# Performance work log

Hardware: AMD Instinct MI355X
Metric: run time of the kernel (lower is better)

## Reference

```python
import math
import jax
import jax.numpy as jnp
from jax import lax

D_MODEL = 1024
BATCH = 16
SEQ = 2048
DEPTH = 4
DEC_BATCH = 128
DEC_SEQ = 8
PAST_LEN = 8192
PAGE_SIZE = 128

N_MIXERS = 3
N_RWKV = (DEPTH + 2) // 3
N_MLA = (DEPTH + 1) // 3
N_MAMBA = DEPTH // 3

RW_HEAD = 64
RW_HEADS = D_MODEL // RW_HEAD
RW_DECAY_LORA = 64
RW_AAA_LORA = 64
RW_MV_LORA = 32
RW_GATE_LORA = 160
RW_LNX_EPS = 64e-5

MLA_HEADS = 16
MLA_Q_LORA = 512
MLA_KV_LORA = 256
MLA_NOPE = 64
MLA_ROPE = 32
MLA_V = 64
MLA_SCALE = 1.0 / math.sqrt(MLA_NOPE + MLA_ROPE)
ROPE_THETA = 10000.0
Q_BLOCK = 128

MB_INNER = 2 * D_MODEL
MB_HEAD = 64
MB_HEADS = MB_INNER // MB_HEAD
MB_GROUPS = 4
MB_STATE = 128
MB_CONV = 4
MB_CONV_DIM = MB_INNER + 2 * MB_GROUPS * MB_STATE
MB_IN_DIM = MB_INNER + MB_CONV_DIM + MB_HEADS
MB_CHUNK = 128

FFN_HIDDEN = 4 * D_MODEL
NORM_EPS = 1e-6
F32 = jnp.float32


def rmsnorm(x, g):
    xf = x.astype(F32)
    y = xf * lax.rsqrt(jnp.mean(xf * xf, axis=-1, keepdims=True) + NORM_EPS)
    return (y * g.astype(F32)).astype(x.dtype)


def rope(x, pos):
    half = MLA_ROPE // 2
    inv = ROPE_THETA ** (-jnp.arange(half, dtype=F32) / half)
    ang = pos.astype(F32)[:, None] * inv[None, :]
    shape = (pos.shape[0],) + (1,) * (x.ndim - 3) + (half,)
    cos = jnp.cos(ang).reshape(shape).astype(x.dtype)
    sin = jnp.sin(ang).reshape(shape).astype(x.dtype)
    x1, x2 = x[..., :half], x[..., half:]
    return jnp.concatenate([x1 * cos - x2 * sin, x2 * cos + x1 * sin], axis=-1)


def sqrelu_ffn(x, w1, w2):
    return jnp.square(jax.nn.relu(x @ w1)) @ w2


def _wkv_step(S, inp):
    r_t, w_t, k_t, v_t, a_t, b_t = inp
    sa = jnp.einsum('bhij,bhj->bhi', S, a_t)
    S = S * w_t[:, :, None, :] + sa[..., None] * b_t[:, :, None, :] + v_t[..., None] * k_t[:, :, None, :]
    return S, jnp.einsum('bhij,bhj->bhi', S, r_t)


def rwkv_mix(x, shift, wkv, v_first, vres, mu, w_rkv, w0, w1, w2, a0, a1, a2,
             g1, g2, k_k, k_a, r_k, lnx_w, lnx_b, w_o):
    b, t, c = x.shape
    hd = (b, t, RW_HEADS, RW_HEAD)
    x_prev = jnp.concatenate([shift[:, None].astype(x.dtype), x[:, :-1]], axis=1)
    xm = x[None] + (x_prev - x)[None] * mu[:, None, None, :]
    rkv = jnp.einsum('pbtc,pcd->pbtd', xm[:3], w_rkv)
    r, k, v = rkv[0], rkv[1], rkv[2]
    w_log = -jax.nn.softplus(-(w0 + jnp.tanh(xm[3] @ w1) @ w2)) - 0.5
    decay = jnp.exp(-jnp.exp(w_log.astype(F32)))
    if vres is None:
        v_first = v
    else:
        v0, v1, v2 = vres
        v = v + (v_first - v) * jax.nn.sigmoid(v0 + (xm[2] @ v1) @ v2)
    a = jax.nn.sigmoid(a0 + (xm[4] @ a1) @ a2)
    g = jax.nn.sigmoid(xm[5] @ g1) @ g2
    kk = (k * k_k).reshape(hd).astype(F32)
    kk = kk / jnp.maximum(jnp.linalg.norm(kk, axis=-1, keepdims=True), 1e-12)
    k = k * (1.0 + (a - 1.0) * k_a)
    rh, kh, vh, ah = [z.reshape(hd).astype(F32) for z in (r, k, v, a)]
    seq = tuple(jnp.moveaxis(z, 1, 0) for z in (rh, decay.reshape(hd), kh, vh, -kk, kk * ah))
    S, y = lax.scan(_wkv_step, wkv.astype(F32), seq)
    y = jnp.moveaxis(y, 0, 1)
    mean = jnp.mean(y, axis=-1, keepdims=True)
    var = jnp.mean(jnp.square(y - mean), axis=-1, keepdims=True)
    y = (y - mean) * lax.rsqrt(var + RW_LNX_EPS) * lnx_w.reshape(RW_HEADS, RW_HEAD) \
        + lnx_b.reshape(RW_HEADS, RW_HEAD)
    y = y + jnp.sum(rh * kh * r_k, axis=-1, keepdims=True) * vh
    out = (y.reshape(b, t, c).astype(x.dtype) * g) @ w_o
    return out, S, x[:, -1], v_first


def mla_project(x, pos, w_in, q_norm, kv_norm, w_uq, qn_norm, qr_norm, kr_norm):
    h = x @ w_in
    q_a = h[..., :MLA_Q_LORA]
    c_raw = h[..., MLA_Q_LORA:MLA_Q_LORA + MLA_KV_LORA]
    kp_raw = h[..., MLA_Q_LORA + MLA_KV_LORA:]
    q = jnp.einsum('btl,lhd->bthd', rmsnorm(q_a, q_norm), w_uq)
    q_nope = rmsnorm(q[..., :MLA_NOPE], qn_norm)
    q_pe = rope(rmsnorm(q[..., MLA_NOPE:], qr_norm), pos)
    c = rmsnorm(c_raw, kv_norm)
    k_pe = rope(rmsnorm(kp_raw, kr_norm), pos)
    return q_nope, q_pe, c, k_pe


def mla_keys(c, w_uk, kn_norm):
    return rmsnorm(jnp.einsum('...r,rhd->...hd', c, w_uk), kn_norm)


def mla_attend(q_nope, q_pe, k_nope, k_pe, c, mask, w_uv):
    s = jnp.einsum('bqhd,bkhd->bhqk', q_nope, k_nope) + jnp.einsum('bqhd,bkd->bhqk', q_pe, k_pe)
    s = jnp.where(mask, s.astype(F32) * MLA_SCALE, -jnp.inf)
    p = jax.nn.softmax(s, axis=-1).astype(c.dtype)
    o_lat = jnp.einsum('bhqk,bkr->bqhr', p, c)
    return jnp.einsum('bqhr,rhd->bqhd', o_lat, w_uv)


def mla_prompt(x, w_in, q_norm, kv_norm, w_uq, w_uk, w_uv, qn_norm, qr_norm, kn_norm, kr_norm, w_o):
    b, t, _ = x.shape
    pos = jnp.arange(t)
    qn, qp, c, kp = mla_project(x, pos, w_in, q_norm, kv_norm, w_uq, qn_norm, qr_norm, kr_norm)
    kn = mla_keys(c, w_uk, kn_norm)
    nb = t // Q_BLOCK
    qn_b = jnp.swapaxes(qn.reshape(b, nb, Q_BLOCK, MLA_HEADS, MLA_NOPE), 0, 1)
    qp_b = jnp.swapaxes(qp.reshape(b, nb, Q_BLOCK, MLA_HEADS, MLA_ROPE), 0, 1)
    kpos = jnp.arange(t)

    def block(args):
        qn_i, qp_i, i = args
        qpos = i * Q_BLOCK + jnp.arange(Q_BLOCK)
        return mla_attend(qn_i, qp_i, kn, kp, c, kpos[None, :] <= qpos[:, None], w_uv)

    o = lax.map(block, (qn_b, qp_b, jnp.arange(nb)))
    o = jnp.swapaxes(o, 0, 1).reshape(b, t, MLA_HEADS * MLA_V)
    return o @ w_o, c, kp


def mla_sample(x, pool_c, pool_kp, page_table, w_in, q_norm, kv_norm, w_uq, w_uk, w_uv,
               qn_norm, qr_norm, kn_norm, kr_norm, w_o):
    b, t, _ = x.shape
    pos = PAST_LEN + jnp.arange(t)
    qn, qp, c, kp = mla_project(x, pos, w_in, q_norm, kv_norm, w_uq, qn_norm, qr_norm, kr_norm)
    n_past = page_table.shape[1] * PAGE_SIZE
    mask = jnp.concatenate([jnp.ones((t, n_past), bool), jnp.tril(jnp.ones((t, t), bool))], axis=1)

    def one_seq(args):
        pt, qn_s, qp_s, c_s, kp_s = args
        c_all = jnp.concatenate([pool_c[pt].reshape(n_past, MLA_KV_LORA), c_s.astype(pool_c.dtype)], axis=0)
        kp_all = jnp.concatenate([pool_kp[pt].reshape(n_past, MLA_ROPE), kp_s.astype(pool_kp.dtype)], axis=0)
        kn_all = mla_keys(c_all, w_uk, kn_norm)
        return mla_attend(qn_s[None], qp_s[None], kn_all[None], kp_all[None], c_all[None], mask, w_uv)[0]

    o = lax.map(one_seq, (page_table, qn, qp, c, kp))
    return o.reshape(b, t, MLA_HEADS * MLA_V) @ w_o, c, kp


def ssd_scan(xh, dt, A, Bm, Cm, h0, chunk):
    b, t = xh.shape[0], xh.shape[1]
    nc = t // chunk
    r = MB_HEADS // MB_GROUPS

    def to_chunks(z):
        return jnp.moveaxis(z.reshape((b, nc, chunk) + z.shape[2:]), 1, 0)

    xc = to_chunks(xh.astype(F32).reshape(b, t, MB_GROUPS, r, MB_HEAD))
    dtc = to_chunks(dt.astype(F32).reshape(b, t, MB_GROUPS, r))
    Bc = to_chunks(Bm.astype(F32))
    Cc = to_chunks(Cm.astype(F32))
    a_gr = A.reshape(MB_GROUPS, r)
    causal = jnp.tril(jnp.ones((chunk, chunk), bool))[None, :, :, None, None]

    def step(h, inp):
        x_q, dt_q, b_q, c_q = inp
        acum = jnp.cumsum(dt_q * a_gr, axis=1)
        seg = acum[:, :, None] - acum[:, None, :]
        lmat = jnp.exp(jnp.where(causal, seg, -jnp.inf))
        xdt = x_q * dt_q[..., None]
        cb = jnp.einsum('bign,bjgn->bijg', c_q, b_q)
        y = jnp.einsum('bijgr,bjgrp->bigrp', cb[..., None] * lmat, xdt)
        y = y + jnp.einsum('bign,bgrpn->bigrp', c_q, h) * jnp.exp(acum)[..., None]
        to_end = jnp.exp(acum[:, -1:] - acum)
        h = h * jnp.exp(acum[:, -1])[..., None, None] \
            + jnp.einsum('bjgn,bjgrp->bgrpn', b_q, xdt * to_end[..., None])
        return h, y

    h, ys = lax.scan(step, h0.astype(F32).reshape(b, MB_GROUPS, r, MB_HEAD, MB_STATE), (xc, dtc, Bc, Cc))
    y = jnp.moveaxis(ys, 0, 1).reshape(b, t, MB_HEADS, MB_HEAD)
    return y, h.reshape(b, MB_HEADS, MB_HEAD, MB_STATE)


def mamba_mix(x, conv_state, ssm_state, w_in, conv_w, conv_b, dt_bias, a_log, d_skip, norm_w, w_o):
    b, t, _ = x.shape
    zxbcdt = x @ w_in
    z = zxbcdt[..., :MB_INNER]
    xbc = zxbcdt[..., MB_INNER:MB_INNER + MB_CONV_DIM]
    dt_raw = zxbcdt[..., MB_INNER + MB_CONV_DIM:]
    xpad = jnp.concatenate([conv_state.astype(xbc.dtype), xbc], axis=1)
    conv = conv_b + sum(xpad[:, j:j + t] * conv_w[j] for j in range(MB_CONV))
    xbc = jax.nn.silu(conv)
    new_conv = xpad[:, t:]
    gn = MB_GROUPS * MB_STATE
    xs = xbc[..., :MB_INNER].reshape(b, t, MB_HEADS, MB_HEAD)
    Bm = xbc[..., MB_INNER:MB_INNER + gn].reshape(b, t, MB_GROUPS, MB_STATE)
    Cm = xbc[..., MB_INNER + gn:].reshape(b, t, MB_GROUPS, MB_STATE)
# ... rest of the reference not shown
```

## Files before the change

kernel.hip:

```cpp
#include <hip/hip_runtime.h>
#include <cstdio>
#include <math.h>
#include <stdint.h>
#include <stddef.h>
#ifdef CPU_EMU
#define DEV inline
#else
#define DEV __device__ __forceinline__
#endif

namespace cfg {
#ifdef CFG_SMALL
constexpr int D = 128, BATCH = 2, SEQ = 32, DEPTH = 4, DB = 3, DS = 8, PAST = 64, PAGE = 16;
constexpr int RW_DL = 16, RW_AL = 16, RW_VL = 8, RW_GL = 24;
constexpr int MH = 2, QL = 64, KVL = 32;
constexpr int MB_GROUPS = 2;
#else
constexpr int D = 1024, BATCH = 16, SEQ = 2048, DEPTH = 4, DB = 128, DS = 8, PAST = 8192, PAGE = 128;
constexpr int RW_DL = 64, RW_AL = 64, RW_VL = 32, RW_GL = 160;
constexpr int MH = 16, QL = 512, KVL = 256;
constexpr int MB_GROUPS = 4;
#endif
constexpr int N_RWKV = (DEPTH + 2) / 3, N_MLA = (DEPTH + 1) / 3, N_MAMBA = DEPTH / 3;
constexpr int RH = 64, RHEADS = D / RH;
// ... 1919 lines not shown
                    r_ = bf2f(in[q].r); const float k0_ = bf2f(in[q].k); v_ = bf2f(in[q].v);
                    e_ = 0.6065306597126334f * fsigmoid(p_w0 + bf2f(*(const LDSP bf16_t*)(lds + RC_LUO + 0 * 4608 + tl * RC_RS + lane * 2)));
                    if (j == 0) fr.vf[(size_t)(m0 + tg) * D + ch] = v_; else v_ = v_ + (in[q].vf - v_) * fsigmoid(p_v0 + bf2f(*(const LDSP bf16_t*)(lds + RC_LUO + 3 * 4608 + tl * RC_RS + lane * 2)));
                    const float as_ = fsigmoid(p_a0 + bf2f(*(const LDSP bf16_t*)(lds + RC_LUO + 1 * 4608 + tl * RC_RS + lane * 2))); float kk_ = k0_ * p_kk;
                    k2_ = k0_ * (1.0f + (as_ - 1.0f) * p_ka);
                    float n_ = red16(kk_ * kk_), e1_ = red16(r_ * k2_ * p_rk);
                    n_ = (rdl(n_, 0) + rdl(n_, 16)) + (rdl(n_, 32) + rdl(n_, 48)); bon_ = (rdl(e1_, 0) + rdl(e1_, 16)) + (rdl(e1_, 32) + rdl(e1_, 48));
                    kk_ *= __builtin_amdgcn_rcpf(fmaxf(__builtin_amdgcn_sqrtf(n_), 1e-12f));
                    a_ = -kk_; b_ = kk_ * as_; g_ = bf2f(*(const LDSP bf16_t*)(lds + RC_LUO + 2 * 4608 + tl * RC_RS + lane * 2));
                }
                q_r[q] = r_; q_k[q] = k2_; q_a[q] = a_; q_b[q] = b_; q_e[q] = e_;
                Ef[tl * 64 + lane] = e_;
                rc_st16(lds + vvo + tl * RC_RS + lane * 2, v_); rc_st16(lds + ggo + tl * RC_RS + lane * 2, g_);
                if (lane == 0) BON[bno + tl] = bon_;
            }
            if (n + 1 < nch) RC_LOADIN(n + 1);
            if (w < 4) {
#pragma unroll
                for (int r = 0; r < 16; ++r) rc_st16(lds + RC_SB + (32 * ib + rc_row(r, h5)) * RC_RS + (32 * jb + l31) * 2, ST[r]);
            }
            __syncthreads();
            { float run = 0.f, base = 0.f;
#pragma unroll
              for (int s = 0; s < 32; ++s) { const float ev = Ef[s * 64 + lane]; if (s == 4 * w) base = run; run += ev; }
              const float cumL = run; float cum = base;
#pragma unroll
              for (int q = 0; q < 4; ++q) { const int tl = 4 * w + q; const float cprev = cum; cum += q_e[q];
                  const float gam = __expf(-cum), gamp = __expf(-cprev), ginv = __expf(cum), glr = __expf(cum - cumL);
                  rc_st16(lds + RC_AT + tl * RC_RS + lane * 2, q_a[q] * gamp); rc_st16(lds + RC_RT + tl * RC_RS + lane * 2, q_r[q] * gam);
                  rc_st16(lds + RC_BB + tl * RC_RS + lane * 2, q_b[q] * ginv); rc_st16(lds + RC_KB + tl * RC_RS + lane * 2, q_k[q] * ginv);
                  rc_st16(lds + RC_BH + tl * RC_RS + lane * 2, q_b[q] * glr); rc_st16(lds + RC_KH + tl * RC_RS + lane * 2, q_k[q] * glr); }
              if (w == 0) GL[lane] = __expf(-cumL); }
            __syncthreads();
            f32x16_t R1;
#pragma unroll
            for (int r = 0; r < 16; ++r) R1[r] = 0.f;
            { int ln = lane; asm volatile("" : "+v"(ln)); const int a31 = ln & 31, a5 = ln >> 5;
              if (w < 4) {
                  const int aoff = (w == 0) ? RC_BB : ((w < 2) ? RC_AT : RC_RT), boff = (w == 0) ? RC_AT : ((w & 1) ? RC_KB : RC_BB);
#pragma unroll
                  for (int ks = 0; ks < 4; ++ks) R1 = MFMA32(rc_nat(lds + aoff, RC_RS, a31, 16 * ks + 8 * a5), rc_nat(lds + boff, RC_RS, a31, 16 * ks + 8 * a5), R1);
#pragma unroll
                  for (int r = 0; r < 16; ++r) { const int rr = rc_row(r, a5), cc = a31;
                      if (w == 0) NAB[rr * 32 + cc] = (rr < cc) ? R1[r] : 0.f;
                      else { const bool keep = (w < 2) ? (cc < rr) : (cc <= rr); rc_st16(lds + (w == 1 ? RC_NAK : (w == 2 ? RC_MRB : RC_MRK)) + rr * RC_NS + cc * 2, keep ? R1[r] : 0.f); } }
              } else {
                  const int aoff = (w < 6) ? RC_AT : RC_RT, ibk = w & 1;
#pragma unroll
                  for (int ks = 0; ks < 4; ++ks) R1 = MFMA32(rc_nat(lds + aoff, RC_RS, a31, 16 * ks + 8 * a5), rc_nat(lds + RC_SB, RC_RS, 32 * ibk + a31, 16 * ks + 8 * a5), R1);
              } }
            __syncthreads();
            if (w == 4 || w == 5) { int ln = lane; asm volatile("" : "+v"(ln)); const int a31 = ln & 31, a5 = ln >> 5, ibk = w & 1;
#pragma unroll
                for (int ks = 0; ks < 2; ++ks) R1 = MFMA32(rc_nat(lds + RC_NAK, RC_NS, a31, 16 * ks + 8 * a5), ss_trfrag(lds + vvo, RC_RS, 16 * ks, 32 * ibk, ln), R1);
#pragma unroll
                for (int r = 0; r < 16; ++r) Ef[rc_row(r, a5) * 64 + 32 * ibk + a31] = R1[r]; }
            __syncthreads();
            if (w > 0 && n > 0) { for (int tl = w - 1; tl < 32; tl += 7) RC_EPI_TOKEN(n - 1, tl); }
            if (w == 0) { float acc[32];
#pragma unroll
                for (int t = 0; t < 32; ++t) acc[t] = Ef[t * 64 + lane];
                RcSub<0>::run(acc, NAB, lds, lane); }
            __syncthreads();
            { int ln = lane; asm volatile("" : "+v"(ln)); const int a31 = ln & 31, a5 = ln >> 5;
              if (w >= 6) { const int ibk = w & 1;
#pragma unroll
                  for (int ks = 0; ks < 2; ++ks) { R1 = MFMA32(rc_nat(lds + RC_MRB, RC_NS, a31, 16 * ks + 8 * a5), ss_trfrag(lds + RC_UT, RC_RS, 16 * ks, 32 * ibk, ln), R1);
                                                   R1 = MFMA32(rc_nat(lds + RC_MRK, RC_NS, a31, 16 * ks + 8 * a5), ss_trfrag(lds + vvo, RC_RS, 16 * ks, 32 * ibk, ln), R1); }
#pragma unroll
                  for (int r = 0; r < 16; ++r) YB[rc_row(r, a5) * 64 + 32 * ibk + a31] = R1[r];
              } else if (w < 4) { const float gl = GL[32 * jb + a31];
#pragma unroll
                  for (int r = 0; r < 16; ++r) ST[r] *= gl;
#pragma unroll
                  for (int ks = 0; ks < 2; ++ks) { ST = MFMA32(ss_trfrag(lds + RC_UT, RC_RS, 16 * ks, 32 * ib, ln), ss_trfrag(lds + RC_BH, RC_RS, 16 * ks, 32 * jb, ln), ST);
                                                   ST = MFMA32(ss_trfrag(lds + vvo, RC_RS, 16 * ks, 32 * ib, ln), ss_trfrag(lds + RC_KH, RC_RS, 16 * ks, 32 * jb, ln), ST); } } }
            __syncthreads();
        }
        { const int nl = nch - 1, tnl = T - nl * 32 < 32 ? T - nl * 32 : 32; for (int tl = w; tl < tnl; tl += 8) RC_EPI_TOKEN(nl, tl); }
#undef RC_EPI_TOKEN
#undef RC_LOADIN
        if (w < 4) { float* so = (sq < BATCH ? c.out + O_WKVP + (((size_t)j * BATCH + sq) * RHEADS + h) * RH * RH : c.out + O_WKVS + (((size_t)j * DB + (sq - BATCH)) * RHEADS + h) * RH * RH);
#pragma unroll
            for (int r = 0; r < 16; ++r) so[(size_t)(32 * ib + rc_row(r, h5)) * RH + 32 * jb + l31] = ST[r]; }
    }
}
template <int ACT, bool ACC>
__device__ __forceinline__ void gemm_dev(const float* __restrict__ A, int lda, const float* __restrict__ B, int ldb, float* C, int ldc, int M, int N, int K, unsigned short (*As)[40], unsigned short (*Bs)[40]) {
    const int tid = threadIdx.x, wave = tid >> 6, lane = tid & 63, wr = wave >> 1, wc = wave & 1, fr = lane & 15, fq = lane >> 4;
    const int ntn = (N + 127) / 128, ntm = (M + 127) / 128;
    for (int tile = blockIdx.x; tile < ntm * ntn; tile += gridDim.x) {
        const int bm = (tile / ntn) * 128, bn = (tile % ntn) * 128;
        f32x4_t acc[2][4];
#pragma unroll
        for (int i = 0; i < 2; ++i)
#pragma unroll
            for (int j = 0; j < 4; ++j) acc[i][j] = (f32x4_t){0.f, 0.f, 0.f, 0.f};
        for (int k0 = 0; k0 < K; k0 += 32) {
#pragma unroll
            for (int it = 0; it < 2; ++it) {
                const int idx = tid + it * 512, row = idx >> 3, c4 = idx & 7, gm = bm + row;
                float4 v = make_float4(0.f, 0.f, 0.f, 0.f);
                if (gm < M) v = *(const float4*)(A + (size_t)gm * lda + k0 + c4 * 4);
                uint2 w; w.x = (unsigned)f2bf(v.x) | ((unsigned)f2bf(v.y) << 16); w.y = (unsigned)f2bf(v.z) | ((unsigned)f2bf(v.w) << 16);
                *(uint2*)&As[row][c4 * 4] = w;
            }
#pragma unroll
            for (int it = 0; it < 2; ++it) {
                const int idx = tid + it * 512, kr = idx >> 5, n4 = idx & 31, gn = bn + n4 * 4;
                float4 v = make_float4(0.f, 0.f, 0.f, 0.f);
                if (gn < N) v = *(const float4*)(B + (size_t)(k0 + kr) * ldb + gn);
                Bs[n4 * 4 + 0][kr] = f2bf(v.x); Bs[n4 * 4 + 1][kr] = f2bf(v.y); Bs[n4 * 4 + 2][kr] = f2bf(v.z); Bs[n4 * 4 + 3][kr] = f2bf(v.w);
            }
            __syncthreads();
            bf16x8_t a[2], b[4];
#pragma unroll
            for (int i = 0; i < 2; ++i) a[i] = *(const bf16x8_t*)&As[wr * 32 + i * 16 + fr][fq * 8];
#pragma unroll
            for (int j = 0; j < 4; ++j) b[j] = *(const bf16x8_t*)&Bs[wc * 64 + j * 16 + fr][fq * 8];
#pragma unroll
            for (int i = 0; i < 2; ++i)
#pragma unroll
                for (int j = 0; j < 4; ++j) acc[i][j] = __builtin_amdgcn_mfma_f32_16x16x32_bf16(a[i], b[j], acc[i][j], 0, 0, 0);
            __syncthreads();
        }
#pragma unroll
        for (int i = 0; i < 2; ++i)
#pragma unroll
            for (int j = 0; j < 4; ++j)
#pragma unroll
                for (int e = 0; e < 4; ++e) {
                    const int row = bm + wr * 32 + i * 16 + fq * 4 + e, col = bn + wc * 64 + j * 16 + fr;
                    if (row < M && col < N) {
                        float v = acc[i][j][e];
                        if (ACT == 1) v = tanhf(v); else if (ACT == 2) v = 1.0f / (1.0f + expf(-v)); else if (ACT == 3) v = v > 0.f ? v * v : 0.f;
                        float* cp = C + (size_t)row * ldc + col; *cp = ACC ? *cp + v : v;
                    }
                }
    }
}

#define MRUN(ph, l) do { ph(c, l, gtid, gsz); xcd_barrier(bar); } while (0)
#define MGEMM(ACT, ACC, A, lda, B, ldb, C, ldc, M, N, K) do { gemm_dev<ACT, ACC>(A, lda, B, ldb, C, ldc, M, N, K, As, Bs); xcd_barrier(bar); } while (0)
#define KS_FFN 16
#define KS_1K 4
#define KS_MB 8
#ifndef ACC_KSPLIT
#define ACC_KSPLIT 1
#endif
#ifndef FFN_DOWN_KSPLIT
#define FFN_DOWN_KSPLIT 1
#endif
#define GBAR() xcd_barrier(bar)
#ifndef PROBE_DUP
#define PROBE_DUP 0
#endif
#define DUP(bit, ...) do { __VA_ARGS__; if (PROBE_DUP & (1 << (bit))) { GBAR(); __VA_ARGS__; } } while (0)
#define GTID_NOW() ((size_t)blockIdx.x * 512 + tid_now())
#define GSZ_NOW() ((size_t)gridDim.x * 512)
#define GW_NOW() ((int)(blockIdx.x * 8 + (tid_now() >> 6)))
#define NGW_NOW() ((int)(gridDim.x * 8))
#define LANE_NOW() ((int)(tid_now() & 63))
#undef MRUN
#undef MGEMM
#define MRUN(ph, l) do { ph(c, l, GTID_NOW(), GSZ_NOW()); xcd_barrier(bar); } while (0)
#define MGEMM(ACT, ACC, A, lda, B, ldb, C, ldc, M, N, K) do { gemm_dev<ACT, ACC>(A, lda, B, ldb, C, ldc, M, N, K, (unsigned short (*)[40])dynlds, (unsigned short (*)[40])(dynlds + 128 * 40 * 2)); xcd_barrier(bar); } while (0)
extern __shared__ __attribute__((aligned(16))) unsigned char dynlds[];

struct MegaArgs { Ctx c; Fast f; FastMla fm; FastRw fr; FastMb fb; unsigned* bar; };
constexpr int LDS_STAGE = 0, LDS_XB = 163840 - 64, LDS_BYTES = 163840;
static_assert(SD_END <= LDS_XB && SS_END <= LDS_XB && RC_END <= LDS_XB, "LDS map");

template <int L>
__device__ __forceinline__ void layer_mix_naive(const Ctx& c, const XcdBarrier& bar) {
    using namespace cfg;
    constexpr int l = L, kind = L % 3, j = L / 3;
    MRUN(ph_norm_mix, l);
    if constexpr (kind == 0) {
        MRUN(ph_rw_mix, l);
        const float* W = c.in[I_WRKV] + (size_t)j * 3 * D * D;
        MGEMM(0, false, c.xm[0], D, W, D, c.r, D, MTOT, D, D);
        MGEMM(0, false, c.xm[1], D, W + (size_t)D * D, D, c.k, D, MTOT, D, D);
        MGEMM(0, false, c.xm[2], D, W + (size_t)2 * D * D, D, c.v, D, MTOT, D, D);
        MGEMM(1, false, c.xm[3], D, c.in[I_W1] + (size_t)j * D * RW_DL, RW_DL, c.hw, RW_DL, MTOT, RW_DL, D);
        MGEMM(0, false, c.hw, RW_DL, c.in[I_W2] + (size_t)j * RW_DL * D, D, c.wpre, D, MTOT, D, RW_DL);
        MGEMM(0, false, c.xm[4], D, c.in[I_A1] + (size_t)j * D * RW_AL, RW_AL, c.ha, RW_AL, MTOT, RW_AL, D);
        MGEMM(0, false, c.ha, RW_AL, c.in[I_A2] + (size_t)j * RW_AL * D, D, c.apre, D, MTOT, D, RW_AL);
        if constexpr (j > 0) {
            MGEMM(0, false, c.xm[2], D, c.in[I_V1] + (size_t)(j - 1) * D * RW_VL, RW_VL, c.hv, RW_VL, MTOT, RW_VL, D);
            MGEMM(0, false, c.hv, RW_VL, c.in[I_V2] + (size_t)(j - 1) * RW_VL * D, D, c.vpre, D, MTOT, D, RW_VL);
        }
        MGEMM(2, false, c.xm[5], D, c.in[I_G1] + (size_t)j * D * RW_GL, RW_GL, c.hg, RW_GL, MTOT, RW_GL, D);
        MGEMM(0, false, c.hg, RW_GL, c.in[I_G2] + (size_t)j * RW_GL * D, D, c.g, D, MTOT, D, RW_GL);
        MRUN(ph_rw_prep, l); MRUN(ph_rw_scan, l); MRUN(ph_rw_post, l);
        MGEMM(0, true, c.yo, D, c.in[I_RWO] + (size_t)j * D * D, D, c.x, D, MTOT, D, D);
    } else if constexpr (kind == 1) {
        MGEMM(0, false, c.xn, D, c.in[I_MWIN] + (size_t)j * D * MLA_IN, MLA_IN, c.mh, MLA_IN, MTOT, MLA_IN, D);
        MRUN(ph_mla_norm1, l);
        MGEMM(0, false, c.qan, QL, c.in[I_WUQ] + (size_t)j * QL * MH * QD, MH * QD, c.q, MH * QD, MTOT, MH * QD, QL);
        MGEMM(0, false, c.c, KVL, c.in[I_WUK] + (size_t)j * KVL * MH * NOPE, MH * NOPE, c.knr, MH * NOPE, MTOT, MH * NOPE, KVL);
        MGEMM(0, false, c.c, KVL, c.in[I_WUV] + (size_t)j * KVL * MH * VD, MH * VD, c.vv, MH * VD, MTOT, MH * VD, KVL);
        MRUN(ph_mla_norm2, l); MRUN(ph_mla_attn_prompt, l); MRUN(ph_mla_score_sample, l); MRUN(ph_mla_softmax_sample, l); MRUN(ph_mla_pv_sample, l); MRUN(ph_mla_out_sample, l);
        MGEMM(0, true, c.ao, MH * VD, c.in[I_MWO] + (size_t)j * MH * VD * D, D, c.x, D, MTOT, D, MH * VD);
    } else {
        MGEMM(0, false, c.xn, D, c.in[I_BWIN] + (size_t)j * D * MB_IN, MB_IN, c.zx, MB_IN, MTOT, MB_IN, D);
        MRUN(ph_mb_conv, l); MRUN(ph_mb_dt, l); MRUN(ph_mb_scan, l); MRUN(ph_mb_gate, l);
        MGEMM(0, true, c.yzn, MB_INNER, c.in[I_BWO] + (size_t)j * MB_INNER * D, D, c.x, D, MTOT, D, MB_INNER);
    }
}


template <int L>
__device__ __forceinline__ void layer_rwkv_fast(const Ctx& c, const Fast& f, const FastRw& fr, const XcdBarrier& bar, LDSP unsigned char* lds) {
    using namespace cfg;
    constexpr int l = L, j = L / 3;
    if (L > 0) { fold_sample_rows(c.x, f.slab, KS_FFN, GW_NOW(), NGW_NOW(), LANE_NOW()); GBAR(); }
    DUP(9, rw_mix_fast(c, fr, l, GW_NOW(), NGW_NOW(), LANE_NOW(), L == 0 ? c.in[I_XP] : nullptr));
    GBAR();
    DUP(7, { pg8::Order<RwSel> S; S.init(MP / 256, MS / 256, 16, D, 1, gridDim.x, blockIdx.x);
      pg8::gemm_phase(lds, pg8::Gemm{fr.xm, fr.wrkvt + (size_t)j * 4096 * D, D, D, (size_t)MTOT * D}, S, EpiRwkv{fr.rkv, fr.hb}); });
    GBAR();
    DUP(2, rw_scan_chunked<j>(c, fr, lds));
    GBAR();
    { pg8::Order<> S; S.init(MP / 256, MS / 256, 4, D, KS_1K, gridDim.x, blockIdx.x);
      pg8::gemm_phase(lds, pg8::Gemm{fr.yo, fr.wot + (size_t)j * D * D, D, D, 0}, S, pg8::EpiAccF32{c.x, D, f.slab, MP / 256, MS / 256, KS_1K, L == 0 ? c.in[I_XP] : nullptr}); }
    if (PROBE_DUP & (1 << 26)) { GBAR(); pg8::Order<> S; S.init(MP / 256, MS / 256, 4, D, KS_1K, gridDim.x, blockIdx.x);
      pg8::gemm_phase(lds, pg8::Gemm{fr.yo, fr.wot + (size_t)j * D * D, D, D, 0}, S, pg8::EpiAccF32{c.hmid, D, f.slab + (size_t)16 * 16 * 65536, MP / 256, MS / 256, KS_1K}); }
    GBAR();
}

__device__ __forceinline__ void layer_mamba_fast(const Ctx& c, const Fast& f, const FastMb& fb, const XcdBarrier& bar, LDSP unsigned char* lds) {
    using namespace cfg;
    constexpr int l = 2, j = 0;
    norm_rows_bf16(c.x, c.in[I_NMIX] + l * D, f.xnb, f.slab, KS_FFN, GW_NOW(), NGW_NOW(), LANE_NOW());
    GBAR();
    DUP(8, { pg8::Order<> S; S.init(MP / 256, MS / 256, 21, D, 1, gridDim.x, blockIdx.x);
      pg8::gemm_phase(lds, pg8::Gemm{f.xnb, fb.wbint, D, D, 0}, S, EpiMamba{fb.zb, fb.xbcr, fb.dtraw}); });
    GBAR();
    DUP(12, mb_conv_fast(c, fb, l, GTID_NOW(), GSZ_NOW(), false));
    GBAR();
    DUP(6, mb_ssd_prompt(c, fb, l, lds); mb_scan_sample(c, fb, l));
    GBAR();
    DUP(13, mb_gate_fast(c, fb, fb.y, l, GW_NOW(), NGW_NOW(), LANE_NOW()));
    GBAR();
    { pg8::Order<> S; S.init(MP / 256, MS / 256, 4, MB_INNER, KS_MB, gridDim.x, blockIdx.x);
      pg8::gemm_phase(lds, pg8::Gemm{fb.yzn, fb.wbot, MB_INNER, MB_INNER, 0}, S, pg8::EpiAccF32{c.x, D, f.slab, MP / 256, MS / 256, KS_MB}); }
    if (PROBE_DUP & (1 << 28)) { GBAR(); pg8::Order<> S; S.init(MP / 256, MS / 256, 4, MB_INNER, KS_MB, gridDim.x, blockIdx.x);
      pg8::gemm_phase(lds, pg8::Gemm{fb.yzn, fb.wbot, MB_INNER, MB_INNER, 0}, S, pg8::EpiAccF32{c.hmid, D, f.slab + (size_t)16 * 16 * 65536, MP / 256, MS / 256, KS_MB}); }
    GBAR();
}

__device__ __forceinline__ void layer_mla_fast(const Ctx& c, const Fast& f, const FastMla& fm, const XcdBarrier& bar, LDSP unsigned char* lds) {
    using namespace cfg;
    constexpr int l = 1, j = 0;
    norm_rows_bf16(c.x, c.in[I_NMIX] + l * D, f.xnb, f.slab, KS_FFN, GW_NOW(), NGW_NOW(), LANE_NOW());
    GBAR();
    DUP(27, { pg8::Order<> S; S.init(MP / 256, MS / 256, 4, D, 1, gridDim.x, blockIdx.x);
      pg8::gemm_phase(lds, pg8::Gemm{f.xnb, fm.wint, D, D, 0}, S, pg8::EpiF32{fm.mh, 1024, 1024}); });
    GBAR();
    DUP(14, mla_norm1_fast(c, fm, j, GW_NOW(), NGW_NOW(), LANE_NOW()));
    GBAR();
    DUP(27, { pg8::Order<> S; S.init(MP / 256, MS / 256, (MH * QD) / 256, QL, 1, gridDim.x, blockIdx.x);
      pg8::gemm_phase(lds, pg8::Gemm{fm.qan, fm.wuqt, QL, QL, 0}, S, pg8::EpiBf16<0>{fm.qraw, MH * QD}); }
    { pg8::Order<> S; S.init(MP / 256, MS / 256, 4, KVL, 1, gridDim.x, blockIdx.x);
      pg8::gemm_phase(lds, pg8::Gemm{fm.cb, fm.wukvt, KVL, KVL, 0}, S, pg8::EpiBf16<0>{fm.kvraw, 2048}); }
    { pg8::Order<> S; S.init(4, 0, MTOT / 256, KVL, 1, gridDim.x, blockIdx.x);
      pg8::gemm_phase(lds, pg8::Gemm{fm.wukvt + (size_t)1024 * KVL, fm.cb, KVL, KVL, 0}, S, pg8::EpiBf16<0>{fm.vT, MTOT}); });
    GBAR();
    DUP(15, mla_norm2_fast(c, fm, j, GW_NOW(), NGW_NOW(), LANE_NOW()));
    { const unsigned t_ = (unsigned)GTID_NOW(); if (t_ < 96) *(pg8::u32x4*)(fm.qs + (size_t)MS * 1536 + t_ * 8) = (pg8::u32x4){0u, 0u, 0u, 0u}; }
    GBAR();
    DUP(5, attn_prompt_fast(fm.qf, fm.knb, fm.kpb, fm.vT, fm.aob, lds));
    __syncthreads();
    DUP(4, mla_sample_decode(c, fm, fm.qs, fm.opart, fm.lpart, j, lds));
    GBAR();
    DUP(16, mla_sample_combine(c, fm, fm.opart, fm.lpart, j, lds));
    GBAR();
    { pg8::Order<> S; S.init(MP / 256, MS / 256, 4, D, KS_1K, gridDim.x, blockIdx.x);
      pg8::gemm_phase(lds, pg8::Gemm{fm.aob, fm.wot, D, D, 0}, S, pg8::EpiAccF32{c.x, D, f.slab, MP / 256, MS / 256, KS_1K}); }
    if (PROBE_DUP & (1 << 27)) { GBAR(); pg8::Order<> S; S.init(MP / 256, MS / 256, 4, D, KS_1K, gridDim.x, blockIdx.x);
      pg8::gemm_phase(lds, pg8::Gemm{fm.aob, fm.wot, D, D, 0}, S, pg8::EpiAccF32{c.hmid, D, f.slab + (size_t)16 * 16 * 65536, MP / 256, MS / 256, KS_1K}); }
    GBAR();
}

template <int L>
__device__ __forceinline__ void layer_ffn_fast(const Ctx& c, const Fast& f, const XcdBarrier& bar, LDSP unsigned char* lds) {
    using namespace cfg;
    norm_rows_bf16(c.x, c.in[I_NFFN] + L * D, f.xnb, f.slab, (L % 3 == 2) ? KS_MB : KS_1K, GW_NOW(), NGW_NOW(), LANE_NOW());
    GBAR();
    DUP(0, { pg8::Order<> S; S.init(MP / 256, MS / 256, FFN / 256, D, 1, gridDim.x, blockIdx.x);
      pg8::gemm_phase(lds, pg8::Gemm{f.xnb, f.w1t + (size_t)L * FFN * D, D, D, 0}, S, pg8::EpiBf16<3>{f.hmidb, FFN}); });
    GBAR();
    { pg8::Order<> S; S.init(MP / 256, MS / 256, D / 256, FFN, (L == DEPTH - 1) ? 1 : KS_FFN, gridDim.x, blockIdx.x);
      pg8::gemm_phase(lds, pg8::Gemm{f.hmidb, f.w2t + (size_t)L * D * FFN, FFN, FFN, 0}, S, pg8::EpiAccF32{c.x, D, f.slab, MP / 256, MS / 256, (L == DEPTH - 1) ? 1 : KS_FFN}); }
    if (PROBE_DUP & (1 << 25)) { GBAR(); pg8::Order<> S; S.init(MP / 256, MS / 256, D / 256, FFN, (L == DEPTH - 1) ? 1 : KS_FFN, gridDim.x, blockIdx.x);
      pg8::gemm_phase(lds, pg8::Gemm{f.hmidb, f.w2t + (size_t)L * D * FFN, FFN, FFN, 0}, S, pg8::EpiAccF32{c.hmid, D, f.slab + (size_t)16 * 16 * 65536, MP / 256, MS / 256, (L == DEPTH - 1) ? 1 : KS_FFN}); }
    GBAR();
}

__global__ void __launch_bounds__(512, 2) mega10(MegaArgs a) {
    LDSP unsigned char* lds = (LDSP unsigned char*)dynlds;
    if (threadIdx.x < 4) ((LDSP unsigned*)(lds + LDS_XB))[threadIdx.x] = 0u;
    __syncthreads();
    XcdBarrier bar = xcd_barrier_post(a.bar, (volatile LAS unsigned*)(lds + LDS_XB));
    const Ctx& c = a.c; const Fast& f = a.f; const FastMla& fm = a.fm; const FastRw& fr = a.fr; const FastMb& fb = a.fb;
    using namespace cfg;
    DUP(10, {
        LDSP float* scr = (LDSP float*)(lds + LDS_STAGE) + (tid_now() >> 6) * (64 * 33);
        for (int l = 0; l < DEPTH; ++l) {
            tr_weight(c.in[I_FW1] + (size_t)l * D * FFN, D, FFN, FFN, f.w1t + (size_t)l * FFN * D, nullptr, scr, GW_NOW(), NGW_NOW(), LANE_NOW());
            tr_weight(c.in[I_FW2] + (size_t)l * FFN * D, FFN, D, D, f.w2t + (size_t)l * D * FFN, nullptr, scr, GW_NOW(), NGW_NOW(), LANE_NOW());
        }
        tr_weight(c.in[I_MWIN], D, MLA_IN, 1024, fm.wint, nullptr, scr, GW_NOW(), NGW_NOW(), LANE_NOW());
        tr_weight(c.in[I_WUQ], QL, MH * QD, MH * QD, fm.wuqt, nullptr, scr, GW_NOW(), NGW_NOW(), LANE_NOW());
        tr_weight(c.in[I_WUK], KVL, MH * NOPE, MH * NOPE, fm.wukvt, nullptr, scr, GW_NOW(), NGW_NOW(), LANE_NOW());
        tr_weight(c.in[I_WUV], KVL, MH * VD, MH * VD, fm.wukvt + (size_t)1024 * KVL, nullptr, scr, GW_NOW(), NGW_NOW(), LANE_NOW());
        tr_weight(c.in[I_MWO], MH * VD, D, D, fm.wot, nullptr, scr, GW_NOW(), NGW_NOW(), LANE_NOW());
        for (int j = 0; j < N_RWKV; ++j) {
            bf16_t* wt = fr.wrkvt + (size_t)j * 4096 * D;
            for (int p = 0; p < 3; ++p) tr_weight(c.in[I_WRKV] + ((size_t)j * 3 + p) * D * D, D, D, D, wt + (size_t)p * D * D, nullptr, scr, GW_NOW(), NGW_NOW(), LANE_NOW());
            tr_weight(c.in[I_W1] + (size_t)j * D * RW_DL, D, RW_DL, 256, wt + (size_t)3072 * D, nullptr, scr, GW_NOW(), NGW_NOW(), LANE_NOW());
            tr_weight(c.in[I_A1] + (size_t)j * D * RW_AL, D, RW_AL, 256, wt + (size_t)3328 * D, nullptr, scr, GW_NOW(), NGW_NOW(), LANE_NOW());
            tr_weight(c.in[I_G1] + (size_t)j * D * RW_GL, D, RW_GL, 256, wt + (size_t)3584 * D, nullptr, scr, GW_NOW(), NGW_NOW(), LANE_NOW());
            tr_weight(j > 0 ? c.in[I_V1] + (size_t)(j - 1) * D * RW_VL : c.in[I_W1], D, j > 0 ? RW_VL : 0, 256, wt + (size_t)3840 * D, nullptr, scr, GW_NOW(), NGW_NOW(), LANE_NOW());
            tr_weight(c.in[I_RWO] + (size_t)j * D * D, D, D, D, fr.wot + (size_t)j * D * D, nullptr, scr, GW_NOW(), NGW_NOW(), LANE_NOW());
            rw_build_lorat(c, fr.lorat + (size_t)j * 4096 * 384, j, GTID_NOW(), GSZ_NOW());
        }
        tr_weight(c.in[I_BWIN], D, MB_IN, 5376, fb.wbint, nullptr, scr, GW_NOW(), NGW_NOW(), LANE_NOW());
        tr_weight(c.in[I_BWO], MB_INNER, D, D, fb.wbot, nullptr, scr, GW_NOW(), NGW_NOW(), LANE_NOW());
        { const size_t np4 = (size_t)MP * D / 4, nt4 = (size_t)MTOT * D / 4;
          for (size_t i = np4 + GTID_NOW(); i < nt4; i += GSZ_NOW()) ((pg8::f32x4*)c.x)[i] = ((const pg8::f32x4*)c.in[I_XS])[i - np4]; }
    });
    GBAR();
    layer_rwkv_fast<0>(c, f, fr, bar, lds); layer_ffn_fast<0>(c, f, bar, lds);
    layer_mla_fast(c, f, fm, bar, lds); layer_ffn_fast<1>(c, f, bar, lds);
    layer_mamba_fast(c, f, fb, bar, lds); layer_ffn_fast<2>(c, f, bar, lds);
    layer_rwkv_fast<3>(c, f, fr, bar, lds); layer_ffn_fast<3>(c, f, bar, lds);
}

extern "C" void kernel_launch(void* const* d_in, const int* in_sizes, int n_in, void* d_out, int out_size, void* d_ws, size_t ws_size, hipStream_t stream) {
    using namespace cfg;
    MegaArgs a{};
    size_t used = setup_ctx(a.c, d_in, d_out, d_ws);
    { Bump b{(char*)d_ws, (size_t)((char*)a.c.xm[0] - (char*)d_ws)}; FastRw& r = a.fr;
      r.xm = (bf16_t*)b.f((size_t)6 * MTOT * D / 2); r.rkv = (bf16_t*)b.f((size_t)MTOT * 3072 / 2); r.hb = (bf16_t*)b.f((size_t)MTOT * 384 / 2); r.lu = (bf16_t*)b.f((size_t)MTOT * 4096 / 2);
      r.ops = b.f((size_t)MTOT * RHEADS * RW_REC + 4096); r.yo = (bf16_t*)b.f((size_t)MTOT * D / 2); r.vf = a.c.vf;
      if (b.off > (size_t)((char*)a.c.hmid - (char*)d_ws) + (size_t)MTOT * FFN * 4) { fprintf(stderr, "RWKV overlay too large\n"); return; } }
    { Bump b{(char*)d_ws, used};
      a.f.xnb = (bf16_t*)b.f((size_t)MTOT * D / 2); a.f.hmidb = (bf16_t*)b.f((size_t)MTOT * FFN / 2);
      a.f.w1t = (bf16_t*)b.f((size_t)DEPTH * FFN * D / 2); a.f.w2t = (bf16_t*)b.f((size_t)DEPTH * FFN * D / 2); a.f.slab = b.f((size_t)2 * 16 * 16 * 65536);
      FastMla& m = a.fm;
      m.mh = b.f((size_t)MTOT * 1024); m.qan = (bf16_t*)b.f((size_t)MTOT * QL / 2); m.cb = (bf16_t*)b.f((size_t)MTOT * KVL / 2); m.kpb = (bf16_t*)b.f((size_t)MTOT * ROPE / 2);
      m.qraw = (bf16_t*)b.f((size_t)MTOT * 1536 / 2); m.kvraw = (bf16_t*)b.f((size_t)MTOT * 2048 / 2); m.qf = (bf16_t*)b.f((size_t)MTOT * 1536 / 2); m.knb = (bf16_t*)b.f((size_t)MTOT * 1024 / 2);
      m.aob = (bf16_t*)b.f((size_t)MTOT * 1024 / 2); m.vT = (bf16_t*)b.f((size_t)MTOT * 1024 / 2); m.qs = (bf16_t*)b.f((size_t)MS * 1536 / 2 + 1024);
      m.opart = b.f((size_t)2 * DB * 128 * 256); m.lpart = b.f((size_t)2 * DB * 128);
      m.wint = (bf16_t*)b.f((size_t)1024 * 1024 / 2); m.wuqt = (bf16_t*)b.f((size_t)1536 * 512 / 2); m.wukvt = (bf16_t*)b.f((size_t)2048 * 256 / 2); m.wot = (bf16_t*)b.f((size_t)1024 * 1024 / 2);
      { FastMb& q = a.fb; q.zb = (bf16_t*)b.f((size_t)MTOT * 2048 / 2); q.xbcr = (bf16_t*)b.f((size_t)MTOT * 3072 / 2); q.dtraw = b.f((size_t)MTOT * 32); q.xbcb = (bf16_t*)b.f((size_t)MTOT * 3072 / 2);
        q.dt = b.f((size_t)MTOT * 32); q.y = a.c.my; q.yzn = (bf16_t*)b.f((size_t)MTOT * 2048 / 2); q.wbint = (bf16_t*)b.f((size_t)5376 * 1024 / 2); q.wbot = (bf16_t*)b.f((size_t)1024 * 2048 / 2); }
      a.fr.wrkvt = (bf16_t*)b.f((size_t)N_RWKV * 4096 * D / 2); a.fr.lorat = (bf16_t*)b.f((size_t)N_RWKV * 4096 * 384 / 2); a.fr.wot = (bf16_t*)b.f((size_t)N_RWKV * D * D / 2);
      used = b.off; }
    if (used > ws_size || n_in != 51) { fprintf(stderr, "workspace too small: need %zu have %zu (n_in %d)\n", used, ws_size, n_in); return; }
    a.bar = (unsigned*)d_ws;
    static int grid = 0;
    if (!grid) {
        int dev = 0, cus = 0, per_cu = 0;
        (void)hipGetDevice(&dev); (void)hipDeviceGetAttribute(&cus, hipDeviceAttributeMultiprocessorCount, dev);
        if (hipFuncSetAttribute((const void*)mega10, hipFuncAttributeMaxDynamicSharedMemorySize, LDS_BYTES) != hipSuccess) { fprintf(stderr, "hipFuncSetAttribute failed\n"); grid = -1; return; }
        (void)hipOccupancyMaxActiveBlocksPerMultiprocessor(&per_cu, (const void*)mega10, 512, LDS_BYTES);
        (void)hipGetLastError();
        grid = per_cu >= 1 ? (cus < 256 ? cus : 256) : -1;
    }
    if (grid <= 0) { fprintf(stderr, "kernel does not fit one workgroup per CU\n"); return; }
    (void)hipMemsetAsync(a.bar, 0, XCD_BAR_WORDS * sizeof(unsigned), stream);
    hipLaunchKernelGGL(mega10, dim3(grid), dim3(512), LDS_BYTES, stream, a);
}
```

Measured before the change: 7.799 ms.

## Defer weight transposes into idle tail blocks of earlier GEMM phases

The upfront prologue that transposed every layer's weights now handles only layer 0's FFN and RWKV weights. The rest (MLA, Mamba, later FFN and RWKV weights, LoRA build) are run by blocks left idle in the last wave of earlier GEMM phases, before the barrier. This hides transpose work behind GEMM tail imbalance. The risk is that the tail blocks run slower than the busy ones and stretch the phase, and that the buffer dependencies between phases must still hold.

Result: no change. 7.757 ms (-0.5%).

```diff
diff --git a/kernel.hip b/kernel.hip
--- a/kernel.hip
+++ b/kernel.hip
@@ -2095,6 +2095,9 @@
 #define FFN_DOWN_KSPLIT 1
 #endif
 #define GBAR() xcd_barrier(bar)
+#define TAIL_IDLE(nunits, body) do { const int G_ = (int)gridDim.x, nbusy_ = (nunits) % G_, me_ = nbusy_ > 0 ? (int)blockIdx.x - nbusy_ : (int)blockIdx.x; \
+    if (me_ >= 0) { __syncthreads(); LDSP float* TSCR = (LDSP float*)(lds + LDS_STAGE) + (tid_now() >> 6) * (64 * 33); \
+        const int TGW = me_ * 8 + (int)(tid_now() >> 6), TNGW = (nbusy_ > 0 ? G_ - nbusy_ : G_) * 8; (void)TSCR; (void)TGW; (void)TNGW; body } } while (0)
 #ifndef PROBE_DUP
 #define PROBE_DUP 0
 #endif
@@ -2154,7 +2157,7 @@
 
 
 template <int L>
-__device__ __forceinline__ void layer_rwkv_fast(const Ctx& c, const Fast& f, const FastRw& fr, const XcdBarrier& bar, LDSP unsigned char* lds) {
+__device__ __forceinline__ void layer_rwkv_fast(const Ctx& c, const Fast& f, const FastRw& fr, const FastMla& fm, const XcdBarrier& bar, LDSP unsigned char* lds) {
     using namespace cfg;
     constexpr int l = L, j = L / 3;
     if (L > 0) { fold_sample_rows(c.x, f.slab, KS_FFN, GW_NOW(), NGW_NOW(), LANE_NOW()); GBAR(); }
@@ -2162,6 +2165,13 @@
     GBAR();
     DUP(7, { pg8::Order<RwSel> S; S.init(MP / 256, MS / 256, 16, D, 1, gridDim.x, blockIdx.x);
       pg8::gemm_phase(lds, pg8::Gemm{fr.xm, fr.wrkvt + (size_t)j * 4096 * D, D, D, (size_t)MTOT * D}, S, EpiRwkv{fr.rkv, fr.hb}); });
+    if (L == 0) TAIL_IDLE((MP / 256 + MS / 256) * 16, {
+        tr_weight(c.in[I_MWIN], D, MLA_IN, 1024, fm.wint, nullptr, TSCR, TGW, TNGW, LANE_NOW());
+        tr_weight(c.in[I_WUQ], QL, MH * QD, MH * QD, fm.wuqt, nullptr, TSCR, TGW, TNGW, LANE_NOW());
+        tr_weight(c.in[I_WUK], KVL, MH * NOPE, MH * NOPE, fm.wukvt, nullptr, TSCR, TGW, TNGW, LANE_NOW());
+        tr_weight(c.in[I_WUV], KVL, MH * VD, MH * VD, fm.wukvt + (size_t)1024 * KVL, nullptr, TSCR, TGW, TNGW, LANE_NOW());
+        tr_weight(c.in[I_MWO], MH * VD, D, D, fm.wot, nullptr, TSCR, TGW, TNGW, LANE_NOW());
+    });
     GBAR();
     DUP(2, rw_scan_chunked<j>(c, fr, lds));
     GBAR();
@@ -2193,13 +2203,18 @@
     GBAR();
 }
 
-__device__ __forceinline__ void layer_mla_fast(const Ctx& c, const Fast& f, const FastMla& fm, const XcdBarrier& bar, LDSP unsigned char* lds) {
+__device__ __forceinline__ void layer_mla_fast(const Ctx& c, const Fast& f, const FastMla& fm, const FastRw& fr, const FastMb& fb, const XcdBarrier& bar, LDSP unsigned char* lds) {
     using namespace cfg;
     constexpr int l = 1, j = 0;
     norm_rows_bf16(c.x, c.in[I_NMIX] + l * D, f.xnb, f.slab, KS_FFN, GW_NOW(), NGW_NOW(), LANE_NOW());
     GBAR();
     DUP(27, { pg8::Order<> S; S.init(MP / 256, MS / 256, 4, D, 1, gridDim.x, blockIdx.x);
       pg8::gemm_phase(lds, pg8::Gemm{f.xnb, fm.wint, D, D, 0}, S, pg8::EpiF32{fm.mh, 1024, 1024}); });
+    TAIL_IDLE((MP / 256 + MS / 256) * 4, {
+        tr_weight(c.in[I_BWIN], D, MB_IN, 5376, fb.wbint, nullptr, TSCR, TGW, TNGW, LANE_NOW());
+        tr_weight(c.in[I_BWO], MB_INNER, D, D, fb.wbot, nullptr, TSCR, TGW, TNGW, LANE_NOW());
+        rw_build_lorat(c, fr.lorat + (size_t)1 * 4096 * 384, 1, (size_t)TGW * 64 + LANE_NOW(), (size_t)TNGW * 64);
+    });
     GBAR();
     DUP(14, mla_norm1_fast(c, fm, j, GW_NOW(), NGW_NOW(), LANE_NOW()));
     GBAR();
@@ -2227,12 +2242,24 @@
 }
 
 template <int L>
-__device__ __forceinline__ void layer_ffn_fast(const Ctx& c, const Fast& f, const XcdBarrier& bar, LDSP unsigned char* lds) {
+__device__ __forceinline__ void layer_ffn_fast(const Ctx& c, const Fast& f, const FastRw& fr, const XcdBarrier& bar, LDSP unsigned char* lds) {
     using namespace cfg;
     norm_rows_bf16(c.x, c.in[I_NFFN] + L * D, f.xnb, f.slab, (L % 3 == 2) ? KS_MB : KS_1K, GW_NOW(), NGW_NOW(), LANE_NOW());
     GBAR();
     DUP(0, { pg8::Order<> S; S.init(MP / 256, MS / 256, FFN / 256, D, 1, gridDim.x, blockIdx.x);
       pg8::gemm_phase(lds, pg8::Gemm{f.xnb, f.w1t + (size_t)L * FFN * D, D, D, 0}, S, pg8::EpiBf16<3>{f.hmidb, FFN}); });
+    if (L + 1 < DEPTH) TAIL_IDLE((MP / 256 + MS / 256) * (FFN / 256), {
+        tr_weight(c.in[I_FW1] + (size_t)(L + 1) * D * FFN, D, FFN, FFN, f.w1t + (size_t)(L + 1) * FFN * D, nullptr, TSCR, TGW, TNGW, LANE_NOW());
+        tr_weight(c.in[I_FW2] + (size_t)(L + 1) * FFN * D, FFN, D, D, f.w2t + (size_t)(L + 1) * D * FFN, nullptr, TSCR, TGW, TNGW, LANE_NOW());
+        if (L == 0) { bf16_t* wt = fr.wrkvt + (size_t)1 * 4096 * D;
+            for (int p = 0; p < 3; ++p) tr_weight(c.in[I_WRKV] + ((size_t)1 * 3 + p) * D * D, D, D, D, wt + (size_t)p * D * D, nullptr, TSCR, TGW, TNGW, LANE_NOW()); }
+        if (L == 1) { bf16_t* wt = fr.wrkvt + (size_t)1 * 4096 * D;
+            tr_weight(c.in[I_W1] + (size_t)1 * D * RW_DL, D, RW_DL, 256, wt + (size_t)3072 * D, nullptr, TSCR, TGW, TNGW, LANE_NOW());
+            tr_weight(c.in[I_A1] + (size_t)1 * D * RW_AL, D, RW_AL, 256, wt + (size_t)3328 * D, nullptr, TSCR, TGW, TNGW, LANE_NOW());
+            tr_weight(c.in[I_G1] + (size_t)1 * D * RW_GL, D, RW_GL, 256, wt + (size_t)3584 * D, nullptr, TSCR, TGW, TNGW, LANE_NOW());
+            tr_weight(c.in[I_V1], D, RW_VL, 256, wt + (size_t)3840 * D, nullptr, TSCR, TGW, TNGW, LANE_NOW());
+            tr_weight(c.in[I_RWO] + (size_t)1 * D * D, D, D, D, fr.wot + (size_t)1 * D * D, nullptr, TSCR, TGW, TNGW, LANE_NOW()); }
+    });
     GBAR();
     { pg8::Order<> S; S.init(MP / 256, MS / 256, D / 256, FFN, (L == DEPTH - 1) ? 1 : KS_FFN, gridDim.x, blockIdx.x);
       pg8::gemm_phase(lds, pg8::Gemm{f.hmidb, f.w2t + (size_t)L * D * FFN, FFN, FFN, 0}, S, pg8::EpiAccF32{c.x, D, f.slab, MP / 256, MS / 256, (L == DEPTH - 1) ? 1 : KS_FFN}); }
@@ -2250,16 +2277,11 @@
     using namespace cfg;
     DUP(10, {
         LDSP float* scr = (LDSP float*)(lds + LDS_STAGE) + (tid_now() >> 6) * (64 * 33);
-        for (int l = 0; l < DEPTH; ++l) {
+        for (int l = 0; l < 1; ++l) {
             tr_weight(c.in[I_FW1] + (size_t)l * D * FFN, D, FFN, FFN, f.w1t + (size_t)l * FFN * D, nullptr, scr, GW_NOW(), NGW_NOW(), LANE_NOW());
             tr_weight(c.in[I_FW2] + (size_t)l * FFN * D, FFN, D, D, f.w2t + (size_t)l * D * FFN, nullptr, scr, GW_NOW(), NGW_NOW(), LANE_NOW());
         }
-        tr_weight(c.in[I_MWIN], D, MLA_IN, 1024, fm.wint, nullptr, scr, GW_NOW(), NGW_NOW(), LANE_NOW());
-        tr_weight(c.in[I_WUQ], QL, MH * QD, MH * QD, fm.wuqt, nullptr, scr, GW_NOW(), NGW_NOW(), LANE_NOW());
-        tr_weight(c.in[I_WUK], KVL, MH * NOPE, MH * NOPE, fm.wukvt, nullptr, scr, GW_NOW(), NGW_NOW(), LANE_NOW());
-        tr_weight(c.in[I_WUV], KVL, MH * VD, MH * VD, fm.wukvt + (size_t)1024 * KVL, nullptr, scr, GW_NOW(), NGW_NOW(), LANE_NOW());
-        tr_weight(c.in[I_MWO], MH * VD, D, D, fm.wot, nullptr, scr, GW_NOW(), NGW_NOW(), LANE_NOW());
-        for (int j = 0; j < N_RWKV; ++j) {
+        for (int j = 0; j < 1; ++j) {
             bf16_t* wt = fr.wrkvt + (size_t)j * 4096 * D;
             for (int p = 0; p < 3; ++p) tr_weight(c.in[I_WRKV] + ((size_t)j * 3 + p) * D * D, D, D, D, wt + (size_t)p * D * D, nullptr, scr, GW_NOW(), NGW_NOW(), LANE_NOW());
             tr_weight(c.in[I_W1] + (size_t)j * D * RW_DL, D, RW_DL, 256, wt + (size_t)3072 * D, nullptr, scr, GW_NOW(), NGW_NOW(), LANE_NOW());
@@ -2269,16 +2291,14 @@
             tr_weight(c.in[I_RWO] + (size_t)j * D * D, D, D, D, fr.wot + (size_t)j * D * D, nullptr, scr, GW_NOW(), NGW_NOW(), LANE_NOW());
             rw_build_lorat(c, fr.lorat + (size_t)j * 4096 * 384, j, GTID_NOW(), GSZ_NOW());
         }
-        tr_weight(c.in[I_BWIN], D, MB_IN, 5376, fb.wbint, nullptr, scr, GW_NOW(), NGW_NOW(), LANE_NOW());
-        tr_weight(c.in[I_BWO], MB_INNER, D, D, fb.wbot, nullptr, scr, GW_NOW(), NGW_NOW(), LANE_NOW());
         { const size_t np4 = (size_t)MP * D / 4, nt4 = (size_t)MTOT * D / 4;
           for (size_t i = np4 + GTID_NOW(); i < nt4; i += GSZ_NOW()) ((pg8::f32x4*)c.x)[i] = ((const pg8::f32x4*)c.in[I_XS])[i - np4]; }
     });
     GBAR();
-    layer_rwkv_fast<0>(c, f, fr, bar, lds); layer_ffn_fast<0>(c, f, bar, lds);
-    layer_mla_fast(c, f, fm, bar, lds); layer_ffn_fast<1>(c, f, bar, lds);
-    layer_mamba_fast(c, f, fb, bar, lds); layer_ffn_fast<2>(c, f, bar, lds);
-    layer_rwkv_fast<3>(c, f, fr, bar, lds); layer_ffn_fast<3>(c, f, bar, lds);
+    layer_rwkv_fast<0>(c, f, fr, fm, bar, lds); layer_ffn_fast<0>(c, f, fr, bar, lds);
+    layer_mla_fast(c, f, fm, fr, fb, bar, lds); layer_ffn_fast<1>(c, f, fr, bar, lds);
+    layer_mamba_fast(c, f, fb, bar, lds); layer_ffn_fast<2>(c, f, fr, bar, lds);
+    layer_rwkv_fast<3>(c, f, fr, fm, bar, lds); layer_ffn_fast<3>(c, f, fr, bar, lds);
 }
 
 extern "C" void kernel_launch(void* const* d_in, const int* in_sizes, int n_in, void* d_out, int out_size, void* d_ws, size_t ws_size, hipStream_t stream) {
```
